# Kernel optimization log

Hardware: AMD Instinct MI355X
Metric: run time of the kernel (lower is better)

Reference implementation:

```python
import jax, jax.numpy as jnp
from jax import lax
import numpy as np

D_MODEL = 1024
BATCH = 8
SEQ = 2048
DEPTH = 2
DEC_BATCH = 128
DEC_SEQ = 4
PAST_LEN = 16384

N_META = 16
CHUNK = 64
N_MIXERS = 4
GROUP_WIDTH = D_MODEL // N_MIXERS
N_HEADS = 4
HEAD_DIM = GROUP_WIDTH // N_HEADS
GLA_DK = HEAD_DIM // 2
GLA_RANK = 16
GLA_GATE_NORM = 16.0
CONV_W = 4
D_FF = -((-8 * D_MODEL) // (3 * 256)) * 256
ALPHA = (2 * DEPTH) ** 0.25
BETA = (8 * DEPTH) ** -0.25
RET_THETA_BASE = 10000.0
LN_EPS = 1e-5
NORM_EPS = 1e-6
GATE_CLAMP = 1e-6
IN_SPLITS = (GROUP_WIDTH, GROUP_WIDTH, GROUP_WIDTH, N_HEADS, N_HEADS, GROUP_WIDTH,
             GROUP_WIDTH, GROUP_WIDTH, GROUP_WIDTH, GROUP_WIDTH,
             N_HEADS * GLA_DK, N_HEADS * GLA_DK, GROUP_WIDTH, GLA_RANK, GROUP_WIDTH,
             GROUP_WIDTH, GROUP_WIDTH, GROUP_WIDTH, GROUP_WIDTH)
VALUE_SPLITS = (2, 8, 12, 17)
D_IN = sum(IN_SPLITS)


def _layer_norm(x, g, b):
    xf = x.astype(jnp.float32)
    mu = jnp.mean(xf, -1, keepdims=True)
    var = jnp.mean(jnp.square(xf - mu), -1, keepdims=True)
    return ((xf - mu) * lax.rsqrt(var + LN_EPS) * g + b).astype(x.dtype)


def _head_rms(o, g):
    o = o * lax.rsqrt(jnp.mean(jnp.square(o), -1, keepdims=True) + NORM_EPS)
    return o.reshape(o.shape[:2] + (-1,)) * g


def _head_group_norm(o, g):
    mu = jnp.mean(o, -1, keepdims=True)
    var = jnp.mean(jnp.square(o - mu), -1, keepdims=True)
    o = (o - mu) * lax.rsqrt(var + LN_EPS)
    return o.reshape(o.shape[:2] + (-1,)) * g


def _l2norm(x):
    x = x.astype(jnp.float32)
    return x * lax.rsqrt(jnp.sum(jnp.square(x), -1, keepdims=True) + NORM_EPS)


def _masked_exp(diff, mask):
    return jnp.where(mask, jnp.exp(jnp.where(mask, diff, 0.0)), 0.0)


def _rope(x, pos):
    half = x.shape[-1] // 2
    inv = 1.0 / (RET_THETA_BASE ** jnp.linspace(0.0, 1.0, half, dtype=jnp.float32))
    ang = pos[:, None] * inv[None, :]
    cos = jnp.cos(ang)[None, :, None, :]
    sin = jnp.sin(ang)[None, :, None, :]
    x1, x2 = x[..., :half], x[..., half:]
    return jnp.concatenate([x1 * cos - x2 * sin, x1 * sin + x2 * cos], -1)


def _gla_chunk(s, inp):
    q, k, v, g = (a.astype(jnp.float32) for a in inp)
    c = q.shape[1]
    b = jnp.cumsum(g, axis=1)
    incl = jnp.tril(jnp.ones((c, c), bool))[None, :, :, None, None]
    diff = b[:, :, None] - b[:, None, :]
    dec = _masked_exp(diff, incl)
    att = jnp.einsum('bthk,bshk,btshk->bhts', q, k, dec)
    o = (jnp.einsum('bthk,bhkv->bthv', q * jnp.exp(b), s)
         + jnp.einsum('bhts,bshv->bthv', att, v))
    b_last = b[:, -1]
    s_new = (jnp.exp(b_last)[..., None] * s
             + jnp.einsum('bshk,bshv->bhkv', k * jnp.exp(b_last[:, None] - b), v))
    return s_new, o


def _delta_chunk(s, inp):
    q, k, v, beta, g = (a.astype(jnp.float32) for a in inp)
    c = q.shape[1]
    b = jnp.cumsum(g, axis=1)
    incl = jnp.tril(jnp.ones((c, c), bool))
    strict = jnp.tril(jnp.ones((c, c), bool), -1)
    diff = (b[:, :, None] - b[:, None, :]).transpose(0, 3, 1, 2)
    dec = _masked_exp(diff, incl[None, None])
    kk = jnp.einsum('bthk,bshk->bhts', k, k)
    qk = jnp.einsum('bthk,bshk->bhts', q, k)
    a_mat = jnp.where(strict, beta.transpose(0, 2, 1)[..., None] * dec * kk, 0.0)
    gam = jnp.exp(b)
    rhs = (beta[..., None] * (v - gam[..., None] * jnp.einsum('bthk,bhkv->bthv', k, s))).transpose(0, 2, 1, 3)
    u = lax.linalg.triangular_solve(a_mat + jnp.eye(c, dtype=jnp.float32), rhs,
                                    left_side=True, lower=True, unit_diagonal=True)
    o = (gam[..., None] * jnp.einsum('bthk,bhkv->bthv', q, s)
         + jnp.einsum('bhts,bhsv->bthv', dec * qk, u))
    b_last = b[:, -1]
    s_new = (jnp.exp(b_last)[..., None, None] * s
             + jnp.einsum('bshk,bhsv->bhkv', k * jnp.exp(b_last[:, None] - b)[..., None], u))
    return s_new, o


def _segmented(step, s0, xs, lead, chunk):
    s = s0.astype(jnp.float32)
    outs = []
    if lead > 0:
        s, o = step(s, tuple(a[:, :lead] for a in xs))
        outs.append(o)
        xs = tuple(a[:, lead:] for a in xs)
    bsz, t = xs[0].shape[:2]
    n = t // chunk
    blocks = tuple(jnp.moveaxis(a.reshape((bsz, n, chunk) + a.shape[2:]), 1, 0) for a in xs)
    s, o = lax.scan(step, s, blocks)
    outs.append(jnp.moveaxis(o, 0, 1).reshape((bsz, t) + o.shape[3:]))
    return s.astype(s0.dtype), jnp.concatenate(outs, axis=1)


def _mixers(h, conv_buf, s_delta, s_hgrn, s_gla, s_ret, pos, lead, chunk, lb,
            w_in, conv_w, a_log, dt_bias, delta_g, hgrn_g, gla_wg, gla_bg, gla_g, ret_g, w_out):
    bsz, t, _ = h.shape
    f32 = jnp.float32
    heads = lambda a: a.reshape(bsz, t, N_HEADS, -1)
    silu = jax.nn.silu
    proj = h @ w_in
    (a_q, a_k, a_v, a_beta, a_alpha, a_gate, b_q, b_f, b_i, b_gate,
     c_q, c_k, c_v, c_lr, c_gate, d_q, d_k, d_v, d_gate) = jnp.split(
        proj, np.cumsum(IN_SPLITS)[:-1].tolist(), axis=-1)

    conv_in = jnp.concatenate([conv_buf.astype(proj.dtype),
                               jnp.concatenate([a_q, a_k, a_v], -1)], axis=1)
    new_conv = conv_in[:, conv_in.shape[1] - (CONV_W - 1):]
    conv_out = silu(sum(conv_in[:, j:j + t] * conv_w[j] for j in range(CONV_W)))
    aq, ak, av = jnp.split(conv_out, 3, axis=-1)
    aq = _l2norm(heads(aq)) * HEAD_DIM ** -0.5
    ak = _l2norm(heads(ak))
    beta = jax.nn.sigmoid(a_beta.astype(f32))
    log_alpha = -jnp.exp(a_log.astype(f32)) * jax.nn.softplus(a_alpha.astype(f32) + dt_bias)
    s_a, o_a = _segmented(_delta_chunk, s_delta, (aq, ak, heads(av), beta, log_alpha), lead, chunk)
    o_a = _head_rms(o_a, delta_g) * silu(a_gate.astype(f32))

    z = heads(b_f).astype(f32)
    lbh = lb.reshape(N_HEADS, HEAD_DIM).astype(f32)
    b_k = (1.0 - lbh) * jax.nn.sigmoid(-z)
    log_f = jnp.log1p(-jnp.clip(b_k, 0.0, 1.0 - GATE_CLAMP))
    s_b, o_b = _segmented(_gla_chunk, s_hgrn, (silu(heads(b_q)), b_k, heads(b_i), log_f), lead, chunk)
    o_b = _head_rms(o_b, hgrn_g) * silu(b_gate.astype(f32))

    c_logg = jax.nn.log_sigmoid((c_lr @ gla_wg + gla_bg).astype(f32)) / GLA_GATE_NORM
    s_c, o_c = _segmented(_gla_chunk, s_gla,
                          (heads(c_q) * GLA_DK ** -0.5, heads(c_k), heads(c_v), heads(c_logg)),
                          lead, chunk)
    o_c = _head_rms(o_c, gla_g) * silu(c_gate.astype(f32))

    dq = _rope(heads(d_q).astype(f32), pos)
    dk = _rope(heads(d_k).astype(f32), pos) * HEAD_DIM ** -0.5
    log_gamma = jnp.log1p(-jnp.exp2(-5.0 - jnp.arange(N_HEADS, dtype=f32)))
    d_logg = jnp.broadcast_to(log_gamma[:, None], dq.shape)
    s_d, o_d = _segmented(_gla_chunk, s_ret, (dq, dk, heads(d_v), d_logg), lead, chunk)
    o_d = _head_group_norm(o_d, ret_g) * silu(d_gate.astype(f32))

    o = jnp.concatenate([o_a, o_b, o_c, o_d], -1).astype(h.dtype) @ w_out
    return o, new_conv, s_a, s_b, s_c, s_d


def _trunk(x, conv_bufs, s_delta, s_hgrn, s_gla, s_ret, pos, lead, chunk, lb,
           w_in, conv_w, delta_a_log, delta_dt_bias, delta_norm_g, hgrn_norm_g,
           gla_w_gate, gla_b_gate, gla_norm_g, ret_norm_g, w_out, ln1_g, ln1_b,
           w_ffn_gate, w_ffn_up, w_ffn_down, ln2_g, ln2_b):
    new = ([], [], [], [], [])
    for l in range(DEPTH):
        m, *st = _mixers(x, conv_bufs[l], s_delta[l], s_hgrn[l], s_gla[l], s_ret[l], pos, lead, chunk,
                         lb[l], w_in[l], conv_w[l], delta_a_log[l], delta_dt_bias[l], delta_norm_g[l],
                         hgrn_norm_g[l], gla_w_gate[l], gla_b_gate[l], gla_norm_g[l], ret_norm_g[l],
                         w_out[l])
        for lst, s in zip(new, st):
            lst.append(s)
        x = _layer_norm(ALPHA * x + m, ln1_g[l], ln1_b[l])
        f = (jax.nn.silu(x @ w_ffn_gate[l]) * (x @ w_ffn_up[l])) @ w_ffn_down[l]
        x = _layer_norm(ALPHA * x + f, ln2_g[l], ln2_b[l])
    return (x,) + tuple(jnp.stack(lst) for lst in new)


def setup_inputs(seed: int = 0) -> dict:
    key = jax.random.key(seed)
    ks = jax.random.split(key, 32)
    f32 = jnp.float32
    nrm = lambda k, shape, scale: jax.random.normal(k, shape, f32) * scale
    col_scale = jnp.concatenate([jnp.full((n,), BETA if i in VALUE_SPLITS else 1.0, f32)
                                 for i, n in enumerate(IN_SPLITS)])
    dt = jnp.exp(jax.random.uniform(ks[13], (DEPTH, N_HEADS), f32, np.log(1e-3), np.log(1e-1)))
    return {
        "x_prompt": nrm(ks[0], (BATCH, SEQ, D_MODEL), 1.0),
        "x_sample": nrm(ks[1], (DEC_BATCH, DEC_SEQ, D_MODEL), 1.0),
        "state_delta_conv": nrm(ks[2], (DEPTH, DEC_BATCH, CONV_W - 1, 3 * GROUP_WIDTH), 1.0),
        "state_delta": nrm(ks[3], (DEPTH, DEC_BATCH, N_HEADS, HEAD_DIM, HEAD_DIM), 0.1),
        "state_hgrn": nrm(ks[4], (DEPTH, DEC_BATCH, N_HEADS, HEAD_DIM, HEAD_DIM), 0.5),
        "state_gla": nrm(ks[5], (DEPTH, DEC_BATCH, N_HEADS, GLA_DK, HEAD_DIM), 0.5),
        "state_ret": nrm(ks[6], (DEPTH, DEC_BATCH, N_HEADS, HEAD_DIM, HEAD_DIM), 0.5),
        "meta_tokens": nrm(ks[7], (N_META, D_MODEL), 1.0),
        "emb_ln_g": 1.0 + nrm(ks[8], (D_MODEL,), 0.02),
        "emb_ln_b": nrm(ks[9], (D_MODEL,), 0.02),
        "w_in": nrm(ks[10], (DEPTH, D_MODEL, D_IN), D_MODEL ** -0.5) * col_scale,
        "conv_w": nrm(ks[11], (DEPTH, CONV_W, 3 * GROUP_WIDTH), CONV_W ** -0.5),
        "delta_a_log": jnp.log(jax.random.uniform(ks[12], (DEPTH, N_HEADS), f32, 1.0, 16.0)),
        "delta_dt_bias": dt + jnp.log(-jnp.expm1(-dt)),
        "delta_norm_g": 1.0 + nrm(ks[14], (DEPTH, GROUP_WIDTH), 0.02),
        "hgrn_lb_logits": nrm(ks[15], (DEPTH, GROUP_WIDTH), 1.0),
        "hgrn_norm_g": 1.0 + nrm(ks[16], (DEPTH, GROUP_WIDTH), 0.02),
        "gla_w_gate": nrm(ks[17], (DEPTH, GLA_RANK, N_HEADS * GLA_DK), GLA_RANK ** -0.5),
        "gla_b_gate": nrm(ks[18], (DEPTH, N_HEADS * GLA_DK), 0.1),
        "gla_norm_g": 1.0 + nrm(ks[19], (DEPTH, GROUP_WIDTH), 0.02),
        "ret_norm_g": 1.0 + nrm(ks[20], (DEPTH, GROUP_WIDTH), 0.02),
        "w_out": nrm(ks[21], (DEPTH, N_MIXERS * GROUP_WIDTH, D_MODEL), D_MODEL ** -0.5) * BETA,
        "ln1_g": 1.0 + nrm(ks[22], (DEPTH, D_MODEL), 0.02),
        "ln1_b": nrm(ks[23], (DEPTH, D_MODEL), 0.02),
        "w_ffn_gate": nrm(ks[24], (DEPTH, D_MODEL, D_FF), D_MODEL ** -0.5) * BETA,
# ... rest of the reference not shown
```

## Files before the change

kernel.hip:

```cpp
#include <hip/hip_runtime.h>
#include <hip/hip_cooperative_groups.h>
#include <cstdio>
#include <cstdint>
namespace cg = cooperative_groups;

#ifndef COOP
#define COOP 1
#endif

typedef unsigned short bf16_t;
typedef short bf16x8 __attribute__((ext_vector_type(8)));
typedef float f32x4 __attribute__((ext_vector_type(4)));

constexpr int DM = 1024, NB = 8, TPR = 2064, NSB = 128, TS = 4;
constexpr int MP = NB * TPR;
constexpr int MS = NSB * TS;
constexpr int MT = MP + MS;
constexpr int DIN = 3864, DINP = 3968, DFF = 2816;
constexpr float ALPHA = 1.41421356237309515f;

constexpr size_t SZ_WIN = (size_t)DINP * 1024 * 2, SZ_WOUT = (size_t)1024 * 1024 * 2, SZ_WGU = (size_t)5632 * 1024 * 2, SZ_WDN = (size_t)1024 * 2816 * 2;
constexpr size_t OFF_CS = 0;
constexpr size_t OFF_WIN = 532480;
constexpr size_t OFF_WOUT = OFF_WIN + 2 * SZ_WIN;
// ... 4 lines not shown
constexpr size_t OFF_X1B = OFF_P;
constexpr size_t OFF_H = OFF_P + (size_t)MT * 1024 * 2;
constexpr size_t OFF_BAR = OFF_P + (size_t)MT * DINP * 2;
constexpr int CEN_CNT = 3520, CEN_TAB = 4096, CEN_TAB2 = 8192;
constexpr size_t BAR_BYTES = 12288 * 4;
constexpr size_t WS_NEED = OFF_BAR + BAR_BYTES;
constexpr size_t DOUT_PS = 36000000;

constexpr size_t O_YP = 0, O_YS = 16777216, O_CP = 17301504, O_CS = 17338368, O_DP = 17928192, O_DS = 18190336,
                 O_HP = 22384640, O_HS = 22646784, O_GP = 26841088, O_GS = 26972160, O_RP = 29069312, O_RS = 29331456;

#define GAS __attribute__((address_space(1)))
struct Params {
  const float* in[29];
  float* out;
  unsigned char* ws;
  __device__ __forceinline__ const float* I(int i) const { return (const float*)(const GAS float*)in[i]; }
  __device__ __forceinline__ float* O() const { return (float*)(GAS float*)out; }
  __device__ __forceinline__ unsigned char* W() const { return (unsigned char*)(GAS unsigned char*)ws; }
};

__device__ __forceinline__ unsigned f2bf(float f) {
  unsigned u = __float_as_uint(f);
  u += 0x7fffu + ((u >> 16) & 1u);
  return u >> 16;
}
typedef float f32x2_t __attribute__((ext_vector_type(2)));
typedef __bf16 bf16x2_t __attribute__((ext_vector_type(2)));
__device__ __forceinline__ unsigned pk2(float lo, float hi) { const f32x2_t v = {lo, hi}; const bf16x2_t b = __builtin_convertvector(v, bf16x2_t); return __builtin_bit_cast(unsigned, b); }
__device__ __forceinline__ float bflo(unsigned u) { return __uint_as_float(u << 16); }
__device__ __forceinline__ float bfhi(unsigned u) { return __uint_as_float(u & 0xffff0000u); }
__device__ __forceinline__ void unpack8(const uint4& r, float* x) {
  x[0] = bflo(r.x); x[1] = bfhi(r.x); x[2] = bflo(r.y); x[3] = bfhi(r.y);
  x[4] = bflo(r.z); x[5] = bfhi(r.z); x[6] = bflo(r.w); x[7] = bfhi(r.w);
}
__device__ __forceinline__ float sigmoidf_(float x) { return __builtin_amdgcn_rcpf(1.0f + __expf(-x)); }
__device__ __forceinline__ float siluf_(float x) { return x * __builtin_amdgcn_rcpf(1.0f + __expf(-x)); }
__device__ __forceinline__ float softplusf_(float x) { return fmaxf(x, 0.f) + __logf(1.0f + __expf(-fabsf(x))); }
__device__ __forceinline__ float red8(float x) {
  x += __shfl_xor(x, 1); x += __shfl_xor(x, 2); x += __shfl_xor(x, 4); return x;
}
__device__ __forceinline__ float dpp_x1(float x) {
  return __int_as_float(__builtin_amdgcn_update_dpp(0, __float_as_int(x), 0xB1, 0xF, 0xF, true));
}
__device__ __forceinline__ float dpp_x2(float x) {
  return __int_as_float(__builtin_amdgcn_update_dpp(0, __float_as_int(x), 0x4E, 0xF, 0xF, true));
}
__device__ __forceinline__ float red4(float x) { x += dpp_x1(x); x += dpp_x2(x); return x; }
__device__ __forceinline__ float wave_sum(float x) {
#pragma unroll
  for (int o = 32; o >= 1; o >>= 1) x += __shfl_xor(x, o);
  return x;
}

__device__ __forceinline__ void convert_weights(const Params& p, char* lds, int w0, int w1, int wstep, const int tid) {
  float* tile = (float*)lds;
  for (int w = w0; w < w1; w += wstep) {
    const int l = w / 3360; int r = w % 3360;
    int mat, kt, rt;
    if (r < 992) { mat = 0; kt = r / 62; rt = r % 62; }
    else if (r < 1248) { r -= 992; mat = 1; kt = r / 16; rt = r % 16; }
    else if (r < 2656) { r -= 1248; mat = 2; kt = r / 88; rt = r % 88; }
    else { r -= 2656; mat = 3; kt = r / 16; rt = r % 16; }
    {
      const int r4 = (tid & 15) * 4, R = rt * 64 + r4, kq = tid >> 4;
      const float* src; int ns; bool valid = true;
      if (mat == 0) { const int rho = R & 31, scol = (R & ~31) + 8 * ((rho & 15) >> 2) + 4 * (rho >> 4) + (rho & 3);
        src = p.I(10) + (size_t)l * 1024 * DIN + scol; ns = DIN; valid = scol < DIN; }
      else if (mat == 1) { src = p.I(21) + (size_t)l * 1024 * 1024 + R; ns = 1024; }
      else if (mat == 2) { const int q = R & 63, f = q >> 4, i = q & 15, ty = f & 1, hid = (R >> 6) * 32 + 8 * (i >> 2) + 4 * (f >> 1) + (i & 3);
        src = (ty ? p.I(25) : p.I(24)) + (size_t)l * 1024 * DFF + hid; ns = DFF; }
      else { src = p.I(26) + (size_t)l * DFF * 1024 + R; ns = 1024; }
      f32x4 v[4];
#pragma unroll
      for (int i = 0; i < 4; ++i) v[i] = valid ? *(const f32x4*)(src + (size_t)(kt * 64 + kq + 16 * i) * ns) : (f32x4){0.f, 0.f, 0.f, 0.f};
#pragma unroll
      for (int i = 0; i < 4; ++i) {
        const int k = kq + 16 * i;
        tile[(r4 + 0) * 65 + k] = v[i][0]; tile[(r4 + 1) * 65 + k] = v[i][1]; tile[(r4 + 2) * 65 + k] = v[i][2]; tile[(r4 + 3) * 65 + k] = v[i][3];
      }
    }
    __syncthreads();
    {
      const int rr = tid >> 2, kc = (tid & 3) * 16;
      const int Kd = (mat == 3) ? DFF : 1024;
      bf16_t* base;
      if (mat == 0) base = (bf16_t*)(p.W() + OFF_WIN + l * SZ_WIN);
      else if (mat == 1) base = (bf16_t*)(p.W() + OFF_WOUT + l * SZ_WOUT);
      else if (mat == 2) base = (bf16_t*)(p.W() + OFF_WGU + l * SZ_WGU);
      else base = (bf16_t*)(p.W() + OFF_WDN + l * SZ_WDN);
      bf16_t* dst = base + (size_t)(rt * 64 + rr) * Kd + kt * 64 + kc;
      const float* s = tile + rr * 65 + kc;
      uint4 a, b;
      a.x = pk2(s[0], s[1]); a.y = pk2(s[2], s[3]); a.z = pk2(s[4], s[5]); a.w = pk2(s[6], s[7]);
      b.x = pk2(s[8], s[9]); b.y = pk2(s[10], s[11]); b.z = pk2(s[12], s[13]); b.w = pk2(s[14], s[15]);
      *(uint4*)dst = a; *(uint4*)(dst + 8) = b;
    }
    __syncthreads();
  }
}

__device__ __forceinline__ void ln_row_regs(f32x4 (&v)[4], const float* g, const float* bb, int lane) {
  float s = 0.f;
#pragma unroll
  for (int i = 0; i < 4; ++i) s += (v[i][0] + v[i][1]) + (v[i][2] + v[i][3]);
  const float mu = wave_sum(s) * (1.0f / 1024.0f);
  float q = 0.f;
#pragma unroll
  for (int i = 0; i < 4; ++i) { const f32x4 d = v[i] - mu; q += (d[0] * d[0] + d[1] * d[1]) + (d[2] * d[2] + d[3] * d[3]); }
  const float rs = rsqrtf(wave_sum(q) * (1.0f / 1024.0f) + 1e-5f);
#pragma unroll
  for (int i = 0; i < 4; ++i) {
    const f32x4 gg = *(const f32x4*)(g + lane * 4 + i * 256), b4 = *(const f32x4*)(bb + lane * 4 + i * 256);
    v[i] = (v[i] - mu) * rs * gg + b4;
  }
}

__device__ __forceinline__ void embed_ln(const Params& p, int bid, int nb, const int tid) {
  const int lane = tid & 63, wv = tid >> 6;
  float* X = (float*)(p.W() + OFF_X);
  bf16_t* Xb = (bf16_t*)p.O();
  for (int row = bid * 4 + wv; row < MT; row += nb * 4) {
    const float* src;
    if (row < MP) { const int b = row / TPR, t = row % TPR;
      src = (t < 16) ? p.I(7) + (size_t)t * 1024 : p.I(0) + ((size_t)b * 2048 + (t - 16)) * 1024; }
    else src = p.I(1) + (size_t)(row - MP) * 1024;
    f32x4 v[4];
#pragma unroll
    for (int i = 0; i < 4; ++i) v[i] = *(const f32x4*)(src + lane * 4 + i * 256);
    ln_row_regs(v, p.I(8), p.I(9), lane);
#pragma unroll
    for (int i = 0; i < 4; ++i) {
      *(f32x4*)(X + (size_t)row * 1024 + lane * 4 + i * 256) = v[i];
      uint2 o; o.x = pk2(v[i][0], v[i][1]); o.y = pk2(v[i][2], v[i][3]);
      *(uint2*)(Xb + (size_t)row * 1024 + lane * 4 + i * 256) = o;
    }
  }
}

__device__ __forceinline__ void rope_table(const Params& p, int bid, int nb, const int tid) {
  float2* cs = (float2*)(p.W() + OFF_CS);
  for (int e = bid * 256 + tid; e < 2068 * 32; e += nb * 256) {
    const int idx = e >> 5, i = e & 31;
    const double pos = (idx < 2064) ? (double)idx : (double)(16384 + idx - 2064);
    const double inv = exp(-((double)i / 31.0) * 9.210340371976184);
    const double ang = pos * inv;
    cs[e] = make_float2((float)cos(ang), (float)sin(ang));
  }
}

__device__ __forceinline__ void ln_phase(const Params& p, const float* g, const float* bb, bf16_t* xb, int final_, int bid, int nb, const int tid) {
  const int lane = tid & 63, wv = tid >> 6;
  float* X = (float*)(p.W() + OFF_X);
  for (int row = bid * 4 + wv; row < MT; row += nb * 4) {
    f32x4 v[4];
#pragma unroll
    for (int i = 0; i < 4; ++i) v[i] = *(const f32x4*)(X + (size_t)row * 1024 + lane * 4 + i * 256);
    ln_row_regs(v, g, bb, lane);
    if (!final_) {
#pragma unroll
      for (int i = 0; i < 4; ++i) {
        *(f32x4*)(X + (size_t)row * 1024 + lane * 4 + i * 256) = v[i];
        uint2 o; o.x = pk2(v[i][0], v[i][1]); o.y = pk2(v[i][2], v[i][3]);
        *(uint2*)(xb + (size_t)row * 1024 + lane * 4 + i * 256) = o;
      }
    } else {
      float* dst = nullptr;
      if (row < MP) { const int b = row / TPR, t = row % TPR; if (t >= 16) dst = p.O() + O_YP + ((size_t)b * 2048 + (t - 16)) * 1024; }
      else dst = p.O() + O_YS + (size_t)(row - MP) * 1024;
      if (dst) {
#pragma unroll
        for (int i = 0; i < 4; ++i) *(f32x4*)(dst + lane * 4 + i * 256) = v[i];
      }
    }
  }
}

enum { EPI_BF16 = 0, EPI_RESID = 1, EPI_SWIGLU = 2 };

template <int EPI>
__device__ __forceinline__ void gemm_tile(const bf16_t* __restrict__ A, const int lda, const bf16_t* __restrict__ Bt, const int ldb,
                                          const int K, const int m0, const int n0, void* Cout, const int ldc, char* lds, const int tid) {
  const int wid = tid >> 6, lane = tid & 63, wr = wid >> 1, wc = wid & 1, fr = lane & 15, fq = lane >> 4;
  f32x4 acc[4][4];
#pragma unroll
  for (int m = 0; m < 4; ++m)
#pragma unroll
    for (int n = 0; n < 4; ++n) acc[m][n] = (f32x4){0.f, 0.f, 0.f, 0.f};
  const int nt = K >> 6;
  auto stage = [&](int kt, int buf) {
#pragma unroll
    for (int i = 0; i < 4; ++i) {
      const int off = tid * 16 + i * 4096;
      const int panel = off >> 13, rem = off & 8191, r = rem >> 6, c = (rem & 63) >> 1;
      const bf16_t* ga = A + (size_t)(m0 + r) * lda + kt * 64 + panel * 32 + c;
      const bf16_t* gb = Bt + (size_t)(n0 + r) * ldb + kt * 64 + panel * 32 + c;
      __builtin_amdgcn_global_load_lds((const unsigned*)ga, (__attribute__((address_space(3))) unsigned*)(lds + buf * 32768 + off), 16, 0, 0);
      __builtin_amdgcn_global_load_lds((const unsigned*)gb, (__attribute__((address_space(3))) unsigned*)(lds + buf * 32768 + 16384 + off), 16, 0, 0);
    }
  };
  stage(0, 0);
  for (int kt = 0; kt < nt; ++kt) {
    asm volatile("s_waitcnt vmcnt(0)" ::: "memory");
    __syncthreads();
    if (kt + 1 < nt) stage(kt + 1, (kt + 1) & 1);
    const char* sa = lds + (kt & 1) * 32768;
    const char* sb = sa + 16384;
#pragma unroll
    for (int ks = 0; ks < 2; ++ks) {
      bf16x8 af[4], bfr[4];
#pragma unroll
      for (int m = 0; m < 4; ++m) af[m] = *(const bf16x8*)(sa + ks * 8192 + (wr * 64 + m * 16 + fr) * 64 + fq * 16);
#pragma unroll
      for (int n = 0; n < 4; ++n) bfr[n] = *(const bf16x8*)(sb + ks * 8192 + (wc * 64 + n * 16 + fr) * 64 + fq * 16);
#pragma unroll
      for (int m = 0; m < 4; ++m)
#pragma unroll
        for (int n = 0; n < 4; ++n) acc[m][n] = __builtin_amdgcn_mfma_f32_16x16x32_bf16(bfr[n], af[m], acc[m][n], 0, 0, 0);
    }
  }
  if (EPI == EPI_RESID) {
    float* C0 = (float*)Cout + (size_t)(m0 + wr * 64 + fr) * ldc + n0 + wc * 64 + fq * 4;
    f32x4 xin[4][4];
#pragma unroll
    for (int m = 0; m < 4; ++m)
#pragma unroll
      for (int n = 0; n < 4; ++n) xin[m][n] = *(const f32x4*)(C0 + (size_t)m * 16 * ldc + n * 16);
#pragma unroll
    for (int m = 0; m < 4; ++m)
#pragma unroll
      for (int n = 0; n < 4; ++n) asm volatile("" : "+v"(xin[m][n]));
#pragma unroll
    for (int m = 0; m < 4; ++m)
#pragma unroll
      for (int n = 0; n < 4; ++n) *(f32x4*)(C0 + (size_t)m * 16 * ldc + n * 16) = xin[m][n] * ALPHA + acc[m][n];
    return;
  }
#pragma unroll
  for (int m = 0; m < 4; ++m) {
    const int row = m0 + wr * 64 + m * 16 + fr;
    if (EPI == EPI_BF16) {
      bf16_t* C = (bf16_t*)Cout + (size_t)row * ldc + n0 + wc * 64 + fq * 8;
#pragma unroll
      for (int pq = 0; pq < 2; ++pq) { uint4 o; o.x = pk2(acc[m][2 * pq][0], acc[m][2 * pq][1]); o.y = pk2(acc[m][2 * pq][2], acc[m][2 * pq][3]);
        o.z = pk2(acc[m][2 * pq + 1][0], acc[m][2 * pq + 1][1]); o.w = pk2(acc[m][2 * pq + 1][2], acc[m][2 * pq + 1][3]); *(uint4*)(C + pq * 32) = o; }
    } else if (EPI == EPI_RESID) {
      float* C = (float*)Cout + (size_t)row * ldc + n0 + wc * 64 + fq * 4;
#pragma unroll
      for (int n = 0; n < 4; ++n) { const f32x4 x = *(const f32x4*)(C + n * 16); *(f32x4*)(C + n * 16) = x * ALPHA + acc[m][n]; }
    } else {
      bf16_t* C = (bf16_t*)Cout + (size_t)row * ldc + (n0 >> 1) + wc * 32 + fq * 8;
      const f32x4 g0 = acc[m][0], u0 = acc[m][1], g1 = acc[m][2], u1 = acc[m][3];
      uint4 o; o.x = pk2(siluf_(g0[0]) * u0[0], siluf_(g0[1]) * u0[1]); o.y = pk2(siluf_(g0[2]) * u0[2], siluf_(g0[3]) * u0[3]);
      o.z = pk2(siluf_(g1[0]) * u1[0], siluf_(g1[1]) * u1[1]); o.w = pk2(siluf_(g1[2]) * u1[2], siluf_(g1[3]) * u1[3]);
      *(uint4*)C = o;
    }
  }
}
template <int EPI>
__device__ __forceinline__ void gemm_phase(const bf16_t* A, int lda, const bf16_t* Bt, int ldb, int K, int ntn, void* C, int ldc, char* lds, int bid, int nb, const int tid) {
  constexpr int GM = 8, nM = MT / 128;
  const int ntiles = nM * ntn, nig = GM * ntn;
  const int pos = (EPI == EPI_BF16 && (nb & 7) == 0) ? (bid & 7) * (nb >> 3) + (bid >> 3) : bid;
  for (int L = pos; L < ntiles; L += nb) {
    int mt, nn;
    if (EPI != EPI_BF16) { mt = L / ntn; nn = L % ntn; }
    else { const int gid = L / nig, fm = gid * GM, gsz = min(nM - fm, GM), rem = L - gid * nig; mt = fm + rem % gsz; nn = rem / gsz; }
    gemm_tile<EPI>(A, lda, Bt, ldb, K, mt * 128, nn * 128, C, ldc, lds, tid);
  }
}

#define XB_TMO      128
#define XB_XCNT(j)  (256  + 64 * (j))
#define XB_XSUB(j)  (1280 + 64 * (j))
#define XB_XGEN(j)  (2304 + 64 * (j))
#define XB_TOP      3328
#define XB_TOPGEN   3392
#define XCD_BAR_WORDS 3456
#define XB_SPIN_CAP (1u << 22)
__device__ __forceinline__ unsigned xb_ld(unsigned* p) { return __hip_atomic_load(p, __ATOMIC_RELAXED, __HIP_MEMORY_SCOPE_AGENT); }
__device__ __forceinline__ unsigned xb_add(unsigned* p, unsigned v) { return __hip_atomic_fetch_add(p, v, __ATOMIC_RELAXED, __HIP_MEMORY_SCOPE_AGENT); }
__device__ __forceinline__ unsigned xb_xcc_id() { return (unsigned)__builtin_amdgcn_s_getreg((3 << 11) | 20) & 0xFu; }
#define XB_SPIN(cond, bar) do { unsigned _sp = 0; while (cond) { __builtin_amdgcn_s_sleep(1); \
    if ((++_sp & 255u) == 0u) { if (xb_ld(&(bar)[XB_TMO])) break; if (_sp > XB_SPIN_CAP) { atomicAdd(&(bar)[XB_TMO], 1u); break; } } } } while (0)
struct XcdBarrier { unsigned* bar; unsigned x; unsigned nloc, nx; };
__device__ __forceinline__ void xcd_barrier_complete(unsigned* bar, unsigned x, unsigned G, unsigned& nloc, unsigned& nx) {
  unsigned sum, cnt, mine, sp = 0u;
  for (;;) {
    sum = 0u; cnt = 0u; mine = 0u;
#pragma unroll
    for (unsigned j = 0; j < 16; ++j) { const unsigned c = xb_ld(&bar[XB_XCNT(j)]); sum += c; cnt += (c > 0u) ? 1u : 0u; mine = (j == x) ? c : mine; }
    if (sum == G) break;
    __builtin_amdgcn_s_sleep(1);
    if ((++sp & 255u) == 0u) { if (xb_ld(&bar[XB_TMO])) break; if (sp > XB_SPIN_CAP) { atomicAdd(&bar[XB_TMO], 1u); break; } }
  }
  nloc = mine > 0u ? mine : 1u; nx = cnt > 0u ? cnt : 1u;
}
__device__ __forceinline__ void xcd_barrier(XcdBarrier& b, const int tid, const unsigned G) {
  asm volatile("s_waitcnt vmcnt(0)" ::: "memory");
  __syncthreads();
  if (tid == 0) {
    unsigned* bar = b.bar;
    __builtin_amdgcn_s_waitcnt(0);
    if (b.nloc == 0u) xcd_barrier_complete(bar, b.x, G, b.nloc, b.nx);
    const unsigned nloc = b.nloc, nx = b.nx;
    const unsigned old = xb_add(&bar[XB_XSUB(b.x)], 1u);
    const unsigned gen = old / nloc;
    if (old + 1u == (gen + 1u) * nloc) {
      __builtin_amdgcn_fence(__ATOMIC_RELEASE, "agent");
      asm volatile("s_waitcnt vmcnt(0)" ::: "memory");
      const unsigned og = xb_add(&bar[XB_TOP], 1u);
      const unsigned tg = og / nx;
      if (og + 1u == (tg + 1u) * nx) xb_add(&bar[XB_TOPGEN], 1u);
      else XB_SPIN(xb_ld(&bar[XB_TOPGEN]) == tg, bar);
      __builtin_amdgcn_fence(__ATOMIC_ACQUIRE, "agent");
      xb_add(&bar[XB_XGEN(b.x)], 1u);
      asm volatile("s_waitcnt vmcnt(0)" ::: "memory");
    } else {
      XB_SPIN(xb_ld(&bar[XB_XGEN(b.x)]) == gen, bar);
      __builtin_amdgcn_fence(__ATOMIC_ACQUIRE, "agent");
      asm volatile("s_waitcnt vmcnt(0)" ::: "memory");
    }
  }
  __syncthreads();
}

template <int N, int RS>
__device__ __forceinline__ void convN(const bf16_t* rawb, const float* cwl, int tt, int off, float (&x)[N]) {
#pragma unroll
  for (int i = 0; i < N; ++i) x[i] = 0.f;
#pragma unroll
  for (int j = 0; j < 4; ++j) {
    float xv[N];
    if (N == 8) { const uint4 rv = *(const uint4*)(rawb + (tt + j) * RS + off); unpack8(rv, xv); }
    else if (N == 4) { const uint2 rv = *(const uint2*)(rawb + (tt + j) * RS + off); xv[0] = bflo(rv.x); xv[1] = bfhi(rv.x); xv[2 % N] = bflo(rv.y); xv[3 % N] = bfhi(rv.y); }
    else { const unsigned rv = *(const unsigned*)(rawb + (tt + j) * RS + off); xv[0] = bflo(rv); xv[1] = bfhi(rv); }
#pragma unroll
    for (int i = 0; i < N; ++i) x[i] += cwl[j * RS + off + i] * xv[i];
  }
#pragma unroll
  for (int i = 0; i < N; ++i) asm volatile("" : "+v"(x[i]));
#pragma unroll
  for (int i = 0; i < N; ++i) x[i] = siluf_(x[i]);
}

template <int MIX, int VN>
__device__ __forceinline__ void load_chunk_fn(const unsigned char* ws, const bf16_t* Pb, const int t, const int T, const int h, const int vcol, const int sub, const int posb,
                                              uint4& R0, uint4& R1, uint2& R2, uint4& R4, uint4& R5, unsigned& ex0, unsigned& ex1) {
  if (t < T) {
    const bf16_t* pr = Pb + (size_t)t * DINP;
    const int vbase = (MIX == 0) ? 512 : (MIX == 1) ? 1544 : (MIX == 2) ? 2312 : 3352;
    if (VN == 4) R2 = *(const uint2*)(pr + vbase + h * 64 + vcol);
    else R2.x = *(const unsigned*)(pr + vbase + h * 64 + vcol);
    if (MIX == 0) {
      R0 = *(const uint4*)(pr + 0 + h * 64 + sub * 8); R1 = *(const uint4*)(pr + 256 + h * 64 + sub * 8);
      ex0 = pr[768 + h]; ex1 = pr[772 + h];
    } else if (MIX == 1) {
      R0 = *(const uint4*)(pr + 1032 + h * 64 + sub * 8); R1 = *(const uint4*)(pr + 1288 + h * 64 + sub * 8);
    } else if (MIX == 2) {
      const uint2 q2 = *(const uint2*)(pr + 2056 + h * 32 + sub * 4), k2 = *(const uint2*)(pr + 2184 + h * 32 + sub * 4);
      R0 = make_uint4(q2.x, q2.y, k2.x, k2.y);
      R1 = *(const uint4*)(pr + 2568); R4 = *(const uint4*)(pr + 2576);
    } else {
      const uint2 ql = *(const uint2*)(pr + 2840 + h * 64 + sub * 4), qh = *(const uint2*)(pr + 2840 + h * 64 + 32 + sub * 4);
      const uint2 kl = *(const uint2*)(pr + 3096 + h * 64 + sub * 4), kh = *(const uint2*)(pr + 3096 + h * 64 + 32 + sub * 4);
      R0 = make_uint4(ql.x, ql.y, qh.x, qh.y); R1 = make_uint4(kl.x, kl.y, kh.x, kh.y);
      const uint4* cs = (const uint4*)(ws + OFF_CS + ((size_t)(posb + t) * 32 + sub * 4) * 8);
      R4 = cs[0]; R5 = cs[1];
    }
  }
}

__device__ __forceinline__ float dpp_hm(float x) {
  return __int_as_float(__builtin_amdgcn_update_dpp(0, __float_as_int(x), 0x141, 0xF, 0xF, true));
}
__device__ __forceinline__ float dpp_rm(float x) {
  return __int_as_float(__builtin_amdgcn_update_dpp(0, __float_as_int(x), 0x140, 0xF, 0xF, true));
}
__device__ __forceinline__ float red8d(float x) { x += dpp_x1(x); x += dpp_x2(x); x += dpp_hm(x); return x; }
template <int KG> __device__ __forceinline__ float redKG(float x) { x = red8d(x); if (KG == 16) x += dpp_rm(x); return x; }

template <int MIX, int KPL>
struct StepIn { float q[KPL], k[KPL], d[KPL]; float v, a, be, qk; };

template <int MIX, int KPL>
__device__ __forceinline__ void load_step(const float* qkdv, const float* scal, int t, int kg, int col, StepIn<MIX, KPL>& s) {
  const float* base = qkdv + t * 256;
#pragma unroll
  for (int i = 0; i < KPL; i += 4) {
    const f32x4 a = *(const f32x4*)(base + kg * KPL + i), b = *(const f32x4*)(base + 64 + kg * KPL + i);
    s.q[i] = a[0]; s.q[i + 1] = a[1]; s.q[i + 2] = a[2]; s.q[i + 3] = a[3];
    s.k[i] = b[0]; s.k[i + 1] = b[1]; s.k[i + 2] = b[2]; s.k[i + 3] = b[3];
    if (MIX == 1 || MIX == 2) { const f32x4 d = *(const f32x4*)(base + 128 + kg * KPL + i); s.d[i] = d[0]; s.d[i + 1] = d[1]; s.d[i + 2] = d[2]; s.d[i + 3] = d[3]; }
  }
  s.v = base[192 + col];
  if (MIX == 0) { const f32x4 c = *(const f32x4*)(scal + t * 4); s.a = c[0]; s.be = c[1]; s.qk = c[2]; }
}

template <int MIX, int KPL, int KG>
__device__ __forceinline__ float do_step(const StepIn<MIX, KPL>& s, float (&S)[KPL], const float gam) {
  if (MIX == 0) {
    float kS0 = 0.f, kS1 = 0.f, qS0 = 0.f, qS1 = 0.f;
#pragma unroll
    for (int i = 0; i < KPL; i += 2) { kS0 += s.k[i] * S[i]; kS1 += s.k[i + 1] * S[i + 1]; qS0 += s.q[i] * S[i]; qS1 += s.q[i + 1] * S[i + 1]; }
    const float kS = redKG<KG>(kS0 + kS1), qS = redKG<KG>(qS0 + qS1);
    const float w = s.be * (s.v - s.a * kS);
#pragma unroll
    for (int i = 0; i < KPL; ++i) S[i] = s.a * S[i] + s.k[i] * w;
    return s.a * qS + s.qk * w;
  } else {
    float o0 = 0.f, o1 = 0.f;
#pragma unroll
    for (int i = 0; i < KPL; i += 2) {
      const float d0 = (MIX == 3) ? gam : s.d[i], d1 = (MIX == 3) ? gam : s.d[i + 1];
// ... 112 lines not shown
        if (sub == 0) {
          const float be = sigmoidf_(bflo(ex0)), al = bflo(ex1);
          const float a = __expf(-Aexp * softplusf_(al + dtb));
          *(f32x4*)(scal + tt * 4) = (f32x4){a, be, qk, 0.f};
        }
      }
    } else if (MIX == 1) {
      if (valid) {
        float q[8], z[8]; unpack8(R0, q); unpack8(R1, z);
        float kk[8], dd[8];
#pragma unroll
        for (int i = 0; i < 8; ++i) { q[i] = siluf_(q[i]); kk[i] = c8[i] * sigmoidf_(-z[i]); dd[i] = 1.0f - fminf(kk[i], 1.0f - 1e-6f); }
        *(f32x4*)(dst + sub * 8) = (f32x4){q[0], q[1], q[2], q[3]}; *(f32x4*)(dst + sub * 8 + 4) = (f32x4){q[4], q[5], q[6], q[7]};
        *(f32x4*)(dst + 64 + sub * 8) = (f32x4){kk[0], kk[1], kk[2], kk[3]}; *(f32x4*)(dst + 64 + sub * 8 + 4) = (f32x4){kk[4], kk[5], kk[6], kk[7]};
        *(f32x4*)(dst + 128 + sub * 8) = (f32x4){dd[0], dd[1], dd[2], dd[3]}; *(f32x4*)(dst + 128 + sub * 8 + 4) = (f32x4){dd[4], dd[5], dd[6], dd[7]};
      }
    } else if (MIX == 2) {
      if (valid) {
        float lr[16]; unpack8(R1, lr); unpack8(R4, lr + 8);
        const float q0 = bflo(R0.x), q1 = bfhi(R0.x), q2 = bflo(R0.y), q3 = bfhi(R0.y);
        const float k0 = bflo(R0.z), k1 = bfhi(R0.z), k2 = bflo(R0.w), k3 = bfhi(R0.w);
        const float sc = 0.17677669529663687f;
        f32x4 xg = (f32x4){c8[0], c8[1], c8[2], c8[3]};
#pragma unroll
        for (int r = 0; r < 16; ++r) xg += lr[r] * *(const f32x4*)(wgl + r * 32 + sub * 4);
        f32x4 dd;
#pragma unroll
        for (int i = 0; i < 4; ++i) { const float ls = fminf(xg[i], 0.f) - __logf(1.0f + __expf(-fabsf(xg[i]))); dd[i] = __expf(ls * 0.0625f); }
        *(f32x4*)(dst + sub * 4) = (f32x4){q0 * sc, q1 * sc, q2 * sc, q3 * sc};
        *(f32x4*)(dst + 64 + sub * 4) = (f32x4){k0, k1, k2, k3};
        *(f32x4*)(dst + 128 + sub * 4) = dd;
      }
    } else {
      if (valid) {
        const float ql[4] = {bflo(R0.x), bfhi(R0.x), bflo(R0.y), bfhi(R0.y)}, qh[4] = {bflo(R0.z), bfhi(R0.z), bflo(R0.w), bfhi(R0.w)};
        const float kl[4] = {bflo(R1.x), bfhi(R1.x), bflo(R1.y), bfhi(R1.y)}, kh[4] = {bflo(R1.z), bfhi(R1.z), bflo(R1.w), bfhi(R1.w)};
        const float cc[4] = {__uint_as_float(R4.x), __uint_as_float(R4.z), __uint_as_float(R5.x), __uint_as_float(R5.z)};
        const float sn[4] = {__uint_as_float(R4.y), __uint_as_float(R4.w), __uint_as_float(R5.y), __uint_as_float(R5.w)};
        f32x4 qa, qb, ka, kb;
#pragma unroll
        for (int i = 0; i < 4; ++i) {
          qa[i] = ql[i] * cc[i] - qh[i] * sn[i]; qb[i] = ql[i] * sn[i] + qh[i] * cc[i];
          ka[i] = (kl[i] * cc[i] - kh[i] * sn[i]) * 0.125f; kb[i] = (kl[i] * sn[i] + kh[i] * cc[i]) * 0.125f;
        }
        *(f32x4*)(dst + sub * 4) = qa; *(f32x4*)(dst + 32 + sub * 4) = qb;
        *(f32x4*)(dst + 64 + sub * 4) = ka; *(f32x4*)(dst + 96 + sub * 4) = kb;
      }
    }
    __syncthreads();
    if (MIX == 0 && t0 + 32 < T) {
      if (tid < 3 * RS / 8) { const uint4 v = *(const uint4*)(rawb + 32 * RS + tid * 8); *(uint4*)(rawb + tid * 8) = v; }
    }
    if (t0 + 32 < T) load_chunk_fn<MIX, VN>(p.W(), Pb, t0 + 32 + tt, T, h, vcol, sub, posb, R0, R1, R2, R4, R5, ex0, ex1);
    {
      StepIn<MIX, KPL> sa, sb;
      float osave = 0.f;
      load_step<MIX, KPL>(qkdv, scal, 0, kg, col, sa);
      for (int t = 0; t < ntok; t += 2) {
        load_step<MIX, KPL>(qkdv, scal, t + 1, kg, col, sb);
        __builtin_amdgcn_sched_barrier(0);
        const float oa = do_step<MIX, KPL, KG>(sa, S, gam);
        osave = (kg == (t & (KG - 1))) ? oa : osave;
        load_step<MIX, KPL>(qkdv, scal, min(t + 2, ntok - 1), kg, col, sa);
        __builtin_amdgcn_sched_barrier(0);
        const float ob = do_step<MIX, KPL, KG>(sb, S, gam);
        osave = (kg == ((t + 1) & (KG - 1))) ? ob : osave;
        if (((t + 2) & (KG - 1)) == 0) obuf[(t + 2 - KG + kg) * CW + col] = osave;
      }
      const int remn = ntok & (KG - 1);
      if (remn != 0 && kg < remn) obuf[(ntok - remn + kg) * CW + col] = osave;
    }
    __syncthreads();
    if (valid) {
      float o[VN];
#pragma unroll
      for (int i = 0; i < VN; ++i) o[i] = obuf[tt * CW + sub * VN + i];
      float s1 = 0.f, s2 = 0.f;
#pragma unroll
      for (int i = 0; i < VN; ++i) { s1 += o[i]; s2 += o[i] * o[i]; }
      s1 = red8d(s1); s2 = red8d(s2);
      if (VN == 4) { uint2 o2; o2.x = pk2(o[0], o[1]); o2.y = pk2(o[2 % VN], o[3 % VN]); *(uint2*)(Ob + (size_t)(t0 + tt) * 1024 + sub * 4) = o2; }
      else *(unsigned*)(Ob + (size_t)(t0 + tt) * 1024 + sub * 2) = pk2(o[0], o[1]);
      if (sub == 0) *(float2*)(PS + (size_t)(t0 + tt) * 128) = make_float2(s1, s2);
    }
  }
  {
    const size_t obase = (MIX == 0) ? (smp ? O_DS : O_DP) : (MIX == 1) ? (smp ? O_HS : O_HP) : (MIX == 2) ? (smp ? O_GS : O_GP) : (smp ? O_RS : O_RP);
    float* so = p.O() + obase + ((size_t)(layer * nBatch + b) * 4 + h) * DK * 64 + part * CW;
#pragma unroll
    for (int i = 0; i < KPL; ++i) so[(kg * KPL + i) * 64 + col] = S[i];
  }
  if (MIX == 0) {
    float* co = p.O() + (smp ? O_CS : O_CP) + (size_t)(layer * nBatch + b) * 3 * 768;
    for (int e = tid; e < 3 * RS; e += 256) { const int j = e / RS, r = e % RS;
      const float v = bflo((unsigned)rawb[(ntok_last + j) * RS + r]);
      if (r < 128) { if (part == 0) co[j * 768 + ((r < 64) ? (h * 64 + r) : (256 + h * 64 + r - 64))] = v; }
      else co[j * 768 + 512 + h * 64 + part * CW + r - 128] = v; }
  }
  __syncthreads();
  }
}

constexpr int ITEMS_PER_SEQ = 40;
__device__ __forceinline__ void scan_dispatch(const Params& p, int layer, int smp, int type, int b0, int bstep, int bend, char* lds, const int tid) {
  const int r = type;
  if (r < 16) scan_part<0>(p, layer, smp, b0, bstep, bend, r >> 2, r & 3, lds, tid);
  else {
    const int r2 = r - 16, mh = 4 + (r2 >> 1), part = r2 & 1, mix = mh >> 2, h = mh & 3;
    if (mix == 1) scan_part<1>(p, layer, smp, b0, bstep, bend, h, part, lds, tid);
    else if (mix == 2) scan_part<2>(p, layer, smp, b0, bstep, bend, h, part, lds, tid);
    else scan_part<3>(p, layer, smp, b0, bstep, bend, h, part, lds, tid);
  }
}

__device__ __forceinline__ int long_item_type(int u, int& b) {
  int type;
  if (u < 64) { b = u >> 3; type = 24 + (u & 7); }
  else if (u < 192) { const int v = u - 64; b = v >> 4; type = v & 15; }
  else if (u < 256) { const int v = u - 192; b = v >> 3; type = 16 + (v & 7); }
  else { const int v = u - 256; b = v >> 3; type = 32 + (v & 7); }
  return type;
}
__device__ __forceinline__ void scan_phase(const Params& p, int layer, char* lds, int bid, int nb, const int tid, const int role, const int ci, const int nprim, const int nsec) {
  constexpr int NPI = NB * ITEMS_PER_SEQ;
  const bool paired = (nprim == 256 && nsec == 256);
  int j = -1, nbs = 1;
  if (paired) {
    int u = -1;
    if (role == 0) u = ci; else if (ci < NPI - 256) u = 256 + ci;
    if (u >= 0) { int b; const int type = long_item_type(u, b); scan_dispatch(p, layer, 0, type, b, 1, b + 1, lds, tid); }
    else { j = ci - (NPI - 256); nbs = 256 - (NPI - 256); }
  } else {
    for (int u = bid; u < NPI; u += nb) { int b; const int type = long_item_type(u, b); scan_dispatch(p, layer, 0, type, b, 1, b + 1, lds, tid); }
    nbs = (nb > NPI) ? nb - NPI : nb; j = (nb > NPI) ? bid - NPI : bid;
  }
  if (j >= 0) {
    const int nsl = (nbs + ITEMS_PER_SEQ - 1) / ITEMS_PER_SEQ;
    for (int jj = j; jj < ITEMS_PER_SEQ * nsl; jj += nbs) scan_dispatch(p, layer, 1, jj % ITEMS_PER_SEQ, jj / ITEMS_PER_SEQ, nsl, NSB, lds, tid);
    if (layer == 0) { __syncthreads(); convert_weights(p, lds, 3360 + j, 6720, nbs, tid); }
  }
}

__device__ __forceinline__ void norm_phase(const Params& p, int layer, int bid, int nb, const int tid) {
  bf16_t* O = (bf16_t*)p.O();
  const bf16_t* P = (const bf16_t*)(p.W() + OFF_P);
  const float* PS = (const float*)((const unsigned char*)p.O() + DOUT_PS);
  const int cg8 = tid & 127;
  const int mh = cg8 >> 3, mix = mh >> 2, h = mh & 3, j0 = (cg8 & 7) * 8;
  const int gcol = (mix == 0) ? 776 : (mix == 1) ? 1800 : (mix == 2) ? 2584 : 3608;
  const float* gsrc = (mix == 0) ? p.I(14) : (mix == 1) ? p.I(16) : (mix == 2) ? p.I(19) : p.I(20);
  float g8[8];
#pragma unroll
  for (int i = 0; i < 8; ++i) g8[i] = gsrc[layer * 256 + h * 64 + j0 + i];
  for (int row = bid * 2 + (tid >> 7); row < MT; row += nb * 2) {
    const uint4 ov = *(const uint4*)(O + (size_t)row * 1024 + cg8 * 8);
    const uint4 gv = *(const uint4*)(P + (size_t)row * DINP + gcol + h * 64 + j0);
    const f32x4 ps = *(const f32x4*)(PS + (size_t)row * 128 + mh * 8);
    float s1 = ps[0] + ps[2], s2 = ps[1] + ps[3];
    if (mix == 0) { const f32x4 ps2 = *(const f32x4*)(PS + (size_t)row * 128 + mh * 8 + 4); s1 += ps2[0] + ps2[2]; s2 += ps2[1] + ps2[3]; }
    float o[8], gt[8]; unpack8(ov, o); unpack8(gv, gt);
    float mu = 0.f, rs;
    if (mix == 3) { mu = s1 * (1.0f / 64.0f); const float var = fmaxf(s2 * (1.0f / 64.0f) - mu * mu, 0.f); rs = rsqrtf(var + 1e-5f); }
    else rs = rsqrtf(s2 * (1.0f / 64.0f) + 1e-6f);
    float r[8];
#pragma unroll
    for (int i = 0; i < 8; ++i) r[i] = (o[i] - mu) * rs * g8[i] * siluf_(gt[i]);
    uint4 o4; o4.x = pk2(r[0], r[1]); o4.y = pk2(r[2], r[3]); o4.z = pk2(r[4], r[5]); o4.w = pk2(r[6], r[7]);
    *(uint4*)(O + (size_t)row * 1024 + cg8 * 8) = o4;
  }
}

constexpr int NPHASE = 17;
__global__ void __launch_bounds__(256, 2) hymba_fwd(Params p_, int ph_lo, int ph_hi) {
  __shared__ __attribute__((aligned(16))) char lds[65536];
  XcdBarrier xb; xb.bar = (unsigned*)(p_.ws + OFF_BAR); xb.x = xb_xcc_id(); xb.nloc = 0u; xb.nx = 0u;
  if (threadIdx.x == 0) (void)xb_add(&xb.bar[XB_XCNT(xb.x)], 1u);
  int role = 0, ci = 0;
  {
    const unsigned key = ((((unsigned)__builtin_amdgcn_s_getreg((31 << 11) | 4)) >> 8) & 0xFFu) | (xb.x << 8);
    if (threadIdx.x == 0) {
      const unsigned slot = xb_add(&xb.bar[CEN_TAB + key], 1u);
      unsigned r;
      if (slot == 0u) { r = xb_add(&xb.bar[CEN_CNT], 1u); __hip_atomic_store(&xb.bar[CEN_TAB2 + key], r + 1u, __ATOMIC_RELAXED, __HIP_MEMORY_SCOPE_AGENT); }
      else { (void)xb_add(&xb.bar[CEN_CNT + 1], 1u); r = 0u; }
      *(volatile unsigned*)(lds) = slot == 0u ? 0u : 1u; *(volatile unsigned*)(lds + 4) = r;
    }
    __syncthreads();
    role = (int)*(volatile unsigned*)(lds); ci = (int)*(volatile unsigned*)(lds + 4);
    __syncthreads();
    role = __builtin_amdgcn_readfirstlane(role); ci = __builtin_amdgcn_readfirstlane(ci);
    if (role != 0) ci = -1 - (int)key;
  }
  int nprim = 0, nsec = 0;
  if (ph_hi < 0) cg::this_grid().sync();
  for (int ph = ph_lo; ph < ph_hi; ++ph) {
    int tid = threadIdx.x, bid = blockIdx.x, nb = gridDim.x;
    asm volatile("" : "+v"(tid));
    asm volatile("" : "+s"(bid), "+s"(nb));
    if (ph > ph_lo) xcd_barrier(xb, tid, (unsigned)nb);
    if (ph == ph_lo + 1) {
      nprim = (int)xb_ld(&xb.bar[CEN_CNT]); nsec = (int)xb_ld(&xb.bar[CEN_CNT + 1]);
      if (role != 0) { const unsigned v = xb_ld(&xb.bar[CEN_TAB2 + (unsigned)(-1 - ci)]); ci = (v > 0u) ? (int)v - 1 : 0; }
      nprim = __builtin_amdgcn_readfirstlane(nprim); nsec = __builtin_amdgcn_readfirstlane(nsec); ci = __builtin_amdgcn_readfirstlane(ci);
    }
    const Params& p = p_;
    if (ph == 0) {
      convert_weights(p, lds, bid, 3360, nb, tid);
      embed_ln(p, bid, nb, tid);
      rope_table(p, bid, nb, tid);
    } else {
      const int l = (ph - 1) / 8, s = (ph - 1) % 8;
      const bf16_t* Xb = (const bf16_t*)p.O();
      bf16_t* X1b = (bf16_t*)(p.W() + OFF_X1B);
      bf16_t* Hb = (bf16_t*)(p.W() + OFF_H);
      float* X = (float*)(p.W() + OFF_X);
      if (s == 0) gemm_phase<EPI_BF16>(Xb, 1024, (const bf16_t*)(p.W() + OFF_WIN + l * SZ_WIN), 1024, 1024, DINP / 128, p.W() + OFF_P, DINP, lds, bid, nb, tid);
      else if (s == 1) scan_phase(p, l, lds, bid, nb, tid, role, ci, nprim, nsec);
      else if (s == 2) norm_phase(p, l, bid, nb, tid);
      else if (s == 3) gemm_phase<EPI_RESID>(Xb, 1024, (const bf16_t*)(p.W() + OFF_WOUT + l * SZ_WOUT), 1024, 1024, 8, X, 1024, lds, bid, nb, tid);
      else if (s == 4) ln_phase(p, p.I(22) + l * 1024, p.I(23) + l * 1024, X1b, 0, bid, nb, tid);
      else if (s == 5) gemm_phase<EPI_SWIGLU>(X1b, 1024, (const bf16_t*)(p.W() + OFF_WGU + l * SZ_WGU), 1024, 1024, 44, Hb, DFF, lds, bid, nb, tid);
      else if (s == 6) gemm_phase<EPI_RESID>(Hb, DFF, (const bf16_t*)(p.W() + OFF_WDN + l * SZ_WDN), DFF, DFF, 8, X, 1024, lds, bid, nb, tid);
      else ln_phase(p, p.I(27) + l * 1024, p.I(28) + l * 1024, (bf16_t*)p.O(), l == 1, bid, nb, tid);
    }
  }
}

extern "C" void kernel_launch(void* const* d_in, const int* in_sizes, int n_in, void* d_out, int out_size, void* d_ws, size_t ws_size,
                              hipStream_t stream) {
  (void)in_sizes; (void)out_size;
  if (n_in < 29 || ws_size < WS_NEED) { fprintf(stderr, "bad args: n_in %d ws %zu need %zu\n", n_in, ws_size, (size_t)WS_NEED); return; }
  Params p{};
  for (int i = 0; i < 29; ++i) p.in[i] = (const float*)d_in[i];
  p.out = (float*)d_out;
  p.ws = (unsigned char*)d_ws;
  static int grid_blocks = 0;
  if (!grid_blocks) {
    int dev = 0, cus = 0, per_cu = 0;
    (void)hipGetDevice(&dev);
    (void)hipDeviceGetAttribute(&cus, hipDeviceAttributeMultiprocessorCount, dev);
    (void)hipOccupancyMaxActiveBlocksPerMultiprocessor(&per_cu, hymba_fwd, 256, 0);
    if (per_cu > 2) per_cu = 2;
    if (per_cu < 1) per_cu = 1;
    grid_blocks = cus * per_cu;
  }
  (void)hipMemsetAsync((unsigned char*)d_ws + OFF_BAR, 0, BAR_BYTES, stream);
  int lo = 0, hi = NPHASE;
  void* args[] = {&p, &lo, &hi};
  hipError_t e = hipLaunchCooperativeKernel((void*)hymba_fwd, dim3(grid_blocks), dim3(256), args, 0, stream);
  if (e != hipSuccess) fprintf(stderr, "cooperative launch failed: %s (grid %d)\n", hipGetErrorString(e), grid_blocks);
}
```

Measured before the change: 2.378 ms.

## Prefetch next rows in LN/norm phases and reorder GEMM staging after LDS reads

```diff
diff --git a/kernel.hip b/kernel.hip
--- a/kernel.hip
+++ b/kernel.hip
@@ -180,10 +180,21 @@
 __device__ __forceinline__ void ln_phase(const Params& p, const float* g, const float* bb, bf16_t* xb, int final_, int bid, int nb, const int tid) {
   const int lane = tid & 63, wv = tid >> 6;
   float* X = (float*)(p.W() + OFF_X);
+  f32x4 nx[4];
+  {
+    const int r0 = min(bid * 4 + wv, MT - 1);
+#pragma unroll
+    for (int i = 0; i < 4; ++i) nx[i] = *(const f32x4*)(X + (size_t)r0 * 1024 + lane * 4 + i * 256);
+  }
   for (int row = bid * 4 + wv; row < MT; row += nb * 4) {
     f32x4 v[4];
 #pragma unroll
-    for (int i = 0; i < 4; ++i) v[i] = *(const f32x4*)(X + (size_t)row * 1024 + lane * 4 + i * 256);
+    for (int i = 0; i < 4; ++i) v[i] = nx[i];
+    {
+      const int rn = min(row + nb * 4, MT - 1);
+#pragma unroll
+      for (int i = 0; i < 4; ++i) nx[i] = *(const f32x4*)(X + (size_t)rn * 1024 + lane * 4 + i * 256);
+    }
     ln_row_regs(v, g, bb, lane);
     if (!final_) {
 #pragma unroll
@@ -231,21 +242,23 @@
   for (int kt = 0; kt < nt; ++kt) {
     asm volatile("s_waitcnt vmcnt(0)" ::: "memory");
     __syncthreads();
-    if (kt + 1 < nt) stage(kt + 1, (kt + 1) & 1);
     const char* sa = lds + (kt & 1) * 32768;
     const char* sb = sa + 16384;
+    bf16x8 af[2][4], bfr[2][4];
 #pragma unroll
     for (int ks = 0; ks < 2; ++ks) {
-      bf16x8 af[4], bfr[4];
-#pragma unroll
-      for (int m = 0; m < 4; ++m) af[m] = *(const bf16x8*)(sa + ks * 8192 + (wr * 64 + m * 16 + fr) * 64 + fq * 16);
-#pragma unroll
-      for (int n = 0; n < 4; ++n) bfr[n] = *(const bf16x8*)(sb + ks * 8192 + (wc * 64 + n * 16 + fr) * 64 + fq * 16);
+#pragma unroll
+      for (int m = 0; m < 4; ++m) af[ks][m] = *(const bf16x8*)(sa + ks * 8192 + (wr * 64 + m * 16 + fr) * 64 + fq * 16);
+#pragma unroll
+      for (int n = 0; n < 4; ++n) bfr[ks][n] = *(const bf16x8*)(sb + ks * 8192 + (wc * 64 + n * 16 + fr) * 64 + fq * 16);
+    }
+    if (kt + 1 < nt) stage(kt + 1, (kt + 1) & 1);
+#pragma unroll
+    for (int ks = 0; ks < 2; ++ks)
 #pragma unroll
       for (int m = 0; m < 4; ++m)
 #pragma unroll
-        for (int n = 0; n < 4; ++n) acc[m][n] = __builtin_amdgcn_mfma_f32_16x16x32_bf16(bfr[n], af[m], acc[m][n], 0, 0, 0);
-    }
+        for (int n = 0; n < 4; ++n) acc[m][n] = __builtin_amdgcn_mfma_f32_16x16x32_bf16(bfr[ks][n], af[ks][m], acc[m][n], 0, 0, 0);
   }
   if (EPI == EPI_RESID) {
     float* C0 = (float*)Cout + (size_t)(m0 + wr * 64 + fr) * ldc + n0 + wc * 64 + fq * 4;
@@ -287,7 +300,7 @@
 }
 template <int EPI>
 __device__ __forceinline__ void gemm_phase(const bf16_t* A, int lda, const bf16_t* Bt, int ldb, int K, int ntn, void* C, int ldc, char* lds, int bid, int nb, const int tid) {
-  constexpr int GM = 8, nM = MT / 128;
+  constexpr int GM = 4, nM = MT / 128;
   const int ntiles = nM * ntn, nig = GM * ntn;
   const int pos = (EPI == EPI_BF16 && (nb & 7) == 0) ? (bid & 7) * (nb >> 3) + (bid >> 3) : bid;
   for (int L = pos; L < ntiles; L += nb) {
@@ -706,12 +719,25 @@
   float g8[8];
 #pragma unroll
   for (int i = 0; i < 8; ++i) g8[i] = gsrc[layer * 256 + h * 64 + j0 + i];
+  uint4 ovn, gvn; f32x4 psn, ps2n = (f32x4){0.f, 0.f, 0.f, 0.f};
+  {
+    const int r0 = min(bid * 2 + (tid >> 7), MT - 1);
+    ovn = *(const uint4*)(O + (size_t)r0 * 1024 + cg8 * 8);
+    gvn = *(const uint4*)(P + (size_t)r0 * DINP + gcol + h * 64 + j0);
+    psn = *(const f32x4*)(PS + (size_t)r0 * 128 + mh * 8);
+    if (mix == 0) ps2n = *(const f32x4*)(PS + (size_t)r0 * 128 + mh * 8 + 4);
+  }
   for (int row = bid * 2 + (tid >> 7); row < MT; row += nb * 2) {
-    const uint4 ov = *(const uint4*)(O + (size_t)row * 1024 + cg8 * 8);
-    const uint4 gv = *(const uint4*)(P + (size_t)row * DINP + gcol + h * 64 + j0);
-    const f32x4 ps = *(const f32x4*)(PS + (size_t)row * 128 + mh * 8);
+    const uint4 ov = ovn, gv = gvn; const f32x4 ps = psn, ps2 = ps2n;
+    {
+      const int rn = min(row + nb * 2, MT - 1);
+      ovn = *(const uint4*)(O + (size_t)rn * 1024 + cg8 * 8);
+      gvn = *(const uint4*)(P + (size_t)rn * DINP + gcol + h * 64 + j0);
+      psn = *(const f32x4*)(PS + (size_t)rn * 128 + mh * 8);
+      if (mix == 0) ps2n = *(const f32x4*)(PS + (size_t)rn * 128 + mh * 8 + 4);
+    }
     float s1 = ps[0] + ps[2], s2 = ps[1] + ps[3];
-    if (mix == 0) { const f32x4 ps2 = *(const f32x4*)(PS + (size_t)row * 128 + mh * 8 + 4); s1 += ps2[0] + ps2[2]; s2 += ps2[1] + ps2[3]; }
+    if (mix == 0) { s1 += ps2[0] + ps2[2]; s2 += ps2[1] + ps2[3]; }
     float o[8], gt[8]; unpack8(ov, o); unpack8(gv, gt);
     float mu = 0.f, rs;
     if (mix == 3) { mu = s1 * (1.0f / 64.0f); const float var = fmaxf(s2 * (1.0f / 64.0f) - mu * mu, 0.f); rs = rsqrtf(var + 1e-5f); }
```

After: 2.346 ms. No clear change (-1.3%).
